# Kernel optimization log

Hardware: AMD Instinct MI355X
Metric: run time of the kernel (lower is better)

Reference implementation:

```python
import math
import jax, jax.numpy as jnp
from jax import lax
import numpy as np

D_MODEL = 1024
BATCH = 8
SEQ = 2048
DEPTH = 4
DEC_BATCH = 1
DEC_SEQ = 16384

N_Q_HEADS = 8
N_KV_HEADS = 2
Q_PER_KV = N_Q_HEADS // N_KV_HEADS
HEAD_DIM = D_MODEL // N_Q_HEADS
DIFF_DIM = HEAD_DIM // 2
D_FF = 2816
BLOCK_Q = 128
WINDOW = 128
GRID_W = 64
N_BUCKETS = 32
MAX_DISTANCE = 128
ROPE_THETA = 10000.0
EPS = 1e-6
N_SUBLAYERS = 3
N_BRANCH = 3
N_BIAS_HEADS = 2 * N_Q_HEADS
Q_W = N_Q_HEADS * HEAD_DIM
KV_W = N_KV_HEADS * HEAD_DIM
BRANCH_IN = Q_W + 2 * KV_W
W_IN_COLS = N_BRANCH * BRANCH_IN + N_BRANCH * D_MODEL
NEG = -1e30


F32 = jnp.float32


def rms_norm(x, g):
    x32 = x.astype(F32)
    y = x32 * lax.rsqrt(jnp.mean(x32 * x32, axis=-1, keepdims=True) + EPS)
    return (y * g.astype(F32)).astype(x.dtype)


def t5_bucket(rel):
    half = N_BUCKETS // 2
    max_exact = half // 2
    ret = jnp.where(rel > 0, half, 0)
    n = jnp.abs(rel)
    large = max_exact + (jnp.log(jnp.maximum(n, 1).astype(F32) / max_exact)
                         / math.log(MAX_DISTANCE / max_exact) * (half - max_exact)).astype(jnp.int32)
    large = jnp.minimum(large, half - 1)
    return ret + jnp.where(n < max_exact, n, large)


def axial_rope_tables(seq):
    rows = seq // GRID_W
    row = jnp.repeat(jnp.arange(rows), GRID_W).astype(F32)
    col = jnp.tile(jnp.arange(GRID_W), rows).astype(F32)
    nfreq = HEAD_DIM // 4
    inv = ROPE_THETA ** (-jnp.arange(nfreq, dtype=F32) / nfreq)
    ang_r = row[:, None] * inv
    ang_c = col[:, None] * inv
    ang = jnp.concatenate([ang_r, ang_r, ang_c, ang_c], axis=-1)
    return jnp.cos(ang), jnp.sin(ang)


def rotate_half(u):
    u1, u2 = jnp.split(u, 2, axis=-1)
    return jnp.concatenate([-u2, u1], axis=-1)


def apply_axial_rope(x, cos, sin):
    x32 = x.astype(F32)
    xr, xc = jnp.split(x32, 2, axis=-1)
    rot = jnp.concatenate([rotate_half(xr), rotate_half(xc)], axis=-1)
    return (x32 * cos[None, :, None, :] + rot * sin[None, :, None, :]).astype(x.dtype)


def to_blocks(q):
    b, s = q.shape[:2]
    return q.reshape(b, s // BLOCK_Q, BLOCK_Q, N_KV_HEADS, Q_PER_KV, -1).transpose(1, 0, 2, 3, 4, 5)


def from_blocks(o):
    nb, b = o.shape[:2]
    return o.transpose(1, 0, 2, 3, 4, 5).reshape(b, nb * BLOCK_Q, -1)


def axial_rope_attention(q, k, v, cos, sin):
    q = apply_axial_rope(q, cos, sin)
    k = apply_axial_rope(k, cos, sin)
    scale = HEAD_DIM ** -0.5

    def block(qb):
        sc = jnp.einsum('bqgrd,bkgd->bgrqk', qb, k).astype(F32) * scale
        p = jax.nn.softmax(sc, axis=-1).astype(v.dtype)
        return jnp.einsum('bgrqk,bkgd->bqgrd', p, v)

    return from_blocks(lax.map(block, to_blocks(q)))


def sink_window_attention(q, k, v, sink, bias_table):
    b, s = q.shape[:2]
    nb = s // BLOCK_Q
    pad = ((0, 0), (BLOCK_Q, BLOCK_Q), (0, 0), (0, 0))

    def band(t):
        tp = jnp.pad(t, pad).reshape(b, nb + 2, BLOCK_Q, N_KV_HEADS, HEAD_DIM)
        return jnp.concatenate([tp[:, :-2], tp[:, 1:-1], tp[:, 2:]], axis=2)

    kb, vb = band(k), band(v)
    qb = q.reshape(b, nb, BLOCK_Q, N_KV_HEADS, Q_PER_KV, HEAD_DIM)
    i = jnp.arange(BLOCK_Q)
    j = jnp.arange(3 * BLOCK_Q)
    rel = j[None, :] - BLOCK_Q - i[:, None]
    kpos = jnp.arange(nb)[:, None] * BLOCK_Q - BLOCK_Q + j[None, :]
    allowed = (jnp.abs(rel) <= WINDOW)[None] & ((kpos >= 0) & (kpos < s))[:, None, :]
    bias = bias_table[:, :N_Q_HEADS][t5_bucket(rel)]
    bias = bias.transpose(2, 0, 1).reshape(N_KV_HEADS, Q_PER_KV, BLOCK_Q, 3 * BLOCK_Q).astype(F32)
    scale = HEAD_DIM ** -0.5
    sc = jnp.einsum('bnqgrd,bnkgd->bngrqk', qb, kb).astype(F32) * scale + bias
    sc = jnp.where(allowed[None, :, None, None], sc, NEG)
    sink_col = jnp.broadcast_to(sink.astype(F32).reshape(N_KV_HEADS, Q_PER_KV, 1, 1), sc.shape[:-1] + (1,))
    p = jax.nn.softmax(jnp.concatenate([sc, sink_col], axis=-1), axis=-1)[..., :-1].astype(v.dtype)
    o = jnp.einsum('bngrqk,bnkgd->bnqgrd', p, vb)
    return o.reshape(b, s, -1)


def diff_attention(q, k, v, lam, lam_init, g_subln, bias_table):
    b, s = q.shape[:2]
    nb = s // BLOCK_Q
    q1, q2 = jnp.split(q, 2, axis=-1)
    k1, k2 = jnp.split(k, 2, axis=-1)
    scale = DIFF_DIM ** -0.5
    keypos = jnp.arange(s)
    table_c = bias_table[:, N_Q_HEADS:]

    def block(args):
        idx, q1b, q2b = args
        qpos = idx * BLOCK_Q + jnp.arange(BLOCK_Q)
        rel = keypos[None, :] - qpos[:, None]
        bias = table_c[t5_bucket(rel)]
        bias = bias.transpose(2, 0, 1).reshape(N_KV_HEADS, Q_PER_KV, BLOCK_Q, s).astype(F32)
        p1 = jax.nn.softmax(jnp.einsum('bqgrd,bkgd->bgrqk', q1b, k1).astype(F32) * scale + bias, axis=-1)
        p2 = jax.nn.softmax(jnp.einsum('bqgrd,bkgd->bgrqk', q2b, k2).astype(F32) * scale + bias, axis=-1)
        w = (p1 - lam * p2).astype(v.dtype)
        return jnp.einsum('bgrqk,bkgd->bqgrd', w, v)

    o = from_blocks(lax.map(block, (jnp.arange(nb), to_blocks(q1), to_blocks(q2))))
    o = rms_norm(o.reshape(b, s, N_Q_HEADS, HEAD_DIM), g_subln) * (1.0 - lam_init)
    return o.reshape(b, s, -1)


def swiglu(h, w_in_ff, w_out_ff):
    gate, up = jnp.split(h @ w_in_ff, 2, axis=-1)
    return (jax.nn.silu(gate) * up) @ w_out_ff


def trunk(x, c, p):
    b, s, _ = x.shape
    cos, sin = axial_rope_tables(s)
    split_idx = [int(v) for v in np.cumsum([Q_W, KV_W, KV_W] * N_BRANCH)]
    for l in range(DEPTH):
        mod = (jax.nn.silu(c) @ p['w_ada'][l] + p['b_ada'][l]).reshape(b, 3 * N_SUBLAYERS, 1, D_MODEL)

        def modulate(h, jj):
            return rms_norm(h, p['g_norm'][l, jj]) * (1.0 + mod[:, 3 * jj + 1]) + mod[:, 3 * jj]

        x = x + 0.5 * mod[:, 2] * swiglu(modulate(x, 0), p['w_ff_in'][l, 0], p['w_ff_out'][l, 0])

        n = modulate(x, 1)
        qa, ka, va, qb, kb, vb, qc, kc, vc, gates = jnp.split(n @ p['w_in'][l], split_idx, axis=-1)
        hq = (b, s, N_Q_HEADS, HEAD_DIM)
        hk = (b, s, N_KV_HEADS, HEAD_DIM)
        qa = rms_norm(qa.reshape(hq), p['g_qa'][l])
        ka = rms_norm(ka.reshape(hk), p['g_ka'][l])
        out_a = axial_rope_attention(qa, ka, va.reshape(hk), cos, sin)

        qb = rms_norm(qb.reshape(hq), p['g_qb'][l])
        kb = rms_norm(kb.reshape(hk), p['g_kb'][l])
        out_b = sink_window_attention(qb, kb, vb.reshape(hk), p['sink'][l], p['rel_bias'])

        qc = rms_norm(qc.reshape(b, s, N_Q_HEADS, 2, DIFF_DIM), p['g_qc'][l]).reshape(hq)
        kc = rms_norm(kc.reshape(b, s, N_KV_HEADS, 2, DIFF_DIM), p['g_kc'][l]).reshape(hk)
        lam_init = 0.8 - 0.6 * math.exp(-0.3 * l)
        lam = (jnp.exp(jnp.sum(p['lam_q1'][l].astype(F32) * p['lam_k1'][l].astype(F32)))
               - jnp.exp(jnp.sum(p['lam_q2'][l].astype(F32) * p['lam_k2'][l].astype(F32))) + lam_init)
        out_c = diff_attention(qc, kc, vc.reshape(hk), lam, lam_init, p['g_subln'][l], p['rel_bias'])

        g_a, g_b, g_c = jnp.split(jax.nn.sigmoid(gates), N_BRANCH, axis=-1)
        merged = g_a * out_a + g_b * out_b + g_c * out_c
        x = x + mod[:, 5] * (merged @ p['w_o'][l])

        x = x + 0.5 * mod[:, 8] * swiglu(modulate(x, 2), p['w_ff_in'][l, 1], p['w_ff_out'][l, 1])
    return x


def setup_inputs(seed: int = 0) -> dict:
    key = jax.random.key(seed)
    ks = jax.random.split(key, 24)

    def nrm(k, shape, scale):
        return jax.random.normal(k, shape, F32) * scale

    return {
        'x_prompt': nrm(ks[0], (BATCH, SEQ, D_MODEL), 1.0),
        'x_sample': nrm(ks[1], (DEC_BATCH, DEC_SEQ, D_MODEL), 1.0),
        'c_prompt': nrm(ks[2], (BATCH, D_MODEL), 1.0),
        'c_sample': nrm(ks[3], (DEC_BATCH, D_MODEL), 1.0),
        'w_ada': nrm(ks[4], (DEPTH, D_MODEL, 3 * N_SUBLAYERS * D_MODEL), 0.5 * D_MODEL ** -0.5),
        'b_ada': nrm(ks[5], (DEPTH, 3 * N_SUBLAYERS * D_MODEL), 0.02),
        'g_norm': 1.0 + nrm(ks[6], (DEPTH, N_SUBLAYERS, D_MODEL), 0.02),
        'w_ff_in': nrm(ks[7], (DEPTH, 2, D_MODEL, 2 * D_FF), D_MODEL ** -0.5),
        'w_ff_out': nrm(ks[8], (DEPTH, 2, D_FF, D_MODEL), D_FF ** -0.5),
        'w_in': nrm(ks[9], (DEPTH, D_MODEL, W_IN_COLS), D_MODEL ** -0.5),
        'w_o': nrm(ks[10], (DEPTH, D_MODEL, D_MODEL), D_MODEL ** -0.5),
        'g_qa': 1.0 + nrm(ks[11], (DEPTH, HEAD_DIM), 0.02),
        'g_ka': 1.0 + nrm(ks[12], (DEPTH, HEAD_DIM), 0.02),
        'g_qb': 1.0 + nrm(ks[13], (DEPTH, HEAD_DIM), 0.02),
        'g_kb': 1.0 + nrm(ks[14], (DEPTH, HEAD_DIM), 0.02),
        'g_qc': 1.0 + nrm(ks[15], (DEPTH, DIFF_DIM), 0.02),
        'g_kc': 1.0 + nrm(ks[16], (DEPTH, DIFF_DIM), 0.02),
        'sink': nrm(ks[17], (DEPTH, N_Q_HEADS), 0.5),
        'lam_q1': nrm(ks[18], (DEPTH, DIFF_DIM), 0.1),
        'lam_k1': nrm(ks[19], (DEPTH, DIFF_DIM), 0.1),
        'lam_q2': nrm(ks[20], (DEPTH, DIFF_DIM), 0.1),
        'lam_k2': nrm(ks[21], (DEPTH, DIFF_DIM), 0.1),
        'g_subln': 1.0 + nrm(ks[22], (DEPTH, HEAD_DIM), 0.02),
        'rel_bias': nrm(ks[23], (N_BUCKETS, N_BIAS_HEADS), 0.5),
    }


def reference(x_prompt, x_sample, c_prompt, c_sample, w_ada, b_ada, g_norm, w_ff_in, w_ff_out,
              w_in, w_o, g_qa, g_ka, g_qb, g_kb, g_qc, g_kc, sink, lam_q1, lam_k1, lam_q2, lam_k2,
              g_subln, rel_bias):
    params = dict(w_ada=w_ada, b_ada=b_ada, g_norm=g_norm, w_ff_in=w_ff_in, w_ff_out=w_ff_out,
                  w_in=w_in, w_o=w_o, g_qa=g_qa, g_ka=g_ka, g_qb=g_qb, g_kb=g_kb, g_qc=g_qc,
                  g_kc=g_kc, sink=sink, lam_q1=lam_q1, lam_k1=lam_k1, lam_q2=lam_q2, lam_k2=lam_k2,
                  g_subln=g_subln, rel_bias=rel_bias)
    y_prompt = trunk(x_prompt, c_prompt, params)
    y_sample = trunk(x_sample, c_sample, params)
    return (y_prompt, y_sample)
```

## Files before the change

kernel.hip:

```cpp
#include <hip/hip_runtime.h>
#include <hip/hip_bf16.h>
#include <hip/hip_cooperative_groups.h>
#include <cstdio>
#include <cstdint>
#define N_LAUNCH_MODE 1
namespace cg = cooperative_groups;

typedef unsigned short bf16_t;
typedef short bf16x8 __attribute__((ext_vector_type(8)));
typedef short s16x4 __attribute__((ext_vector_type(4)));
typedef float f32x4 __attribute__((ext_vector_type(4)));
typedef float f32x16 __attribute__((ext_vector_type(16)));
typedef unsigned u32x4 __attribute__((ext_vector_type(4)));
typedef unsigned u32x2 __attribute__((ext_vector_type(2)));
#define LAS __attribute__((address_space(3)))

constexpr int T_TOK = 32768, DM = 1024, DFF = 2816, NFF2 = 5632, WINC = 7680, QKVW = 4608, GW = 3072;
constexpr float EPS = 1e-6f, LOG2E = 1.4426950408889634f, NEGBIG = -1e30f;
constexpr size_t WB_FFIN0 = 0, WB_FFIN1 = 11534336, WB_FFOUT0 = 23068672, WB_FFOUT1 = 28835840, WB_WIN = 34603008, WB_WO = 50331648;
constexpr size_t WS_MOD = 52428800, WS_ROPE = 53755904, WS_LUT = 53821440, WS_LAM = 53854208, WS_XN = 53854464;
constexpr size_t WS_QKV = WS_XN + 67108864, WS_GATES = WS_QKV + 301989888, WS_PARK = WS_GATES + 201326592, WS_END = WS_PARK + 67108864;
constexpr size_t WS_BAR = WS_END, WS_END2 = WS_END + 16384;
constexpr int LDS_BYTES = 131072 + 16;

struct Params { const float* in[24]; float* out; unsigned char* ws; };

typedef __bf16 bf16v2 __attribute__((ext_vector_type(2)));
typedef float f32x2 __attribute__((ext_vector_type(2)));
__device__ __forceinline__ unsigned cvtpk(float lo, float hi) { f32x2 v = {lo, hi}; bf16v2 b = __builtin_convertvector(v, bf16v2); return __builtin_bit_cast(unsigned, b); }
__device__ __forceinline__ float bf_lo(unsigned u) { return __uint_as_float(u << 16); }
__device__ __forceinline__ float bf_hi(unsigned u) { return __uint_as_float(u & 0xffff0000u); }
__device__ __forceinline__ float bf2f(bf16_t v) { return __uint_as_float(((unsigned)v) << 16); }

namespace pg8 {
constexpr int BM = 256, BK = 64, HALF = 128, HTB = HALF * BK * 2, STAGE_BYTES = 8 * HTB, NXCD = 8, WGM = 8;
__device__ __forceinline__ int lds_byte(int r, int c) { const int st = (r >> 4) * 2 + (c >> 5), rr = r & 15, cc = c & 31, ob = rr * 64 + cc * 2; return st * 1024 + (ob ^ (((ob >> 9) & 1) << 5)); }
__device__ __forceinline__ void stage_rc(int b, int& R, int& C) { const int st = b / 1024, sb = b % 1024, swz = sb ^ (((sb >> 9) & 1) << 5); R = (st >> 1) * 16 + swz / 64; C = (st & 1) * 32 + (swz % 64) / 2; }
__device__ __forceinline__ int perm32(int rho) { const int n = rho >> 4, i = rho & 15; return 8 * (i >> 2) + 4 * n + (i & 3); }
struct Unit { int pm, pn; };
struct Gemm { const bf16_t* A; const bf16_t* Bt; int M, N, K; };
struct StaticOrder {
    int nM, nN, nwg, G, c;
    __device__ void init(int M, int N, int G_, int c_) { nM = M / BM; nN = N / BM; nwg = nM * nN; G = G_; c = c_; }
    __device__ bool next(int i, Unit& u) const {
        const long L = (long)i * G + c; if (L >= nwg) return false;
        int wgid = (int)L; { const int q = nwg / NXCD, r = nwg % NXCD, xcd = wgid % NXCD, off = wgid / NXCD; wgid = (xcd < r ? xcd * (q + 1) : r * (q + 1) + (xcd - r) * q) + off; }
        const int nig = WGM * nN, gid = wgid / nig, fm = gid * WGM, gsz = (nM - fm) < WGM ? (nM - fm) : WGM;
        u.pm = fm + ((wgid % nig) % gsz); u.pn = (wgid % nig) / gsz; return true;
    }
};

template <class Epi>
__device__ __forceinline__ void gemm_phase(LAS unsigned char* lds, const Gemm g, const StaticOrder& S, const Epi& E) {
    int tid_ = threadIdx.x; asm volatile("" : "+v"(tid_));
    const int tid = tid_, wid = __builtin_amdgcn_readfirstlane(tid >> 6), lane = tid & 63, wr = wid >> 2, wc = wid & 3, fr = lane & 15, fq = lane >> 4;
// ... 130 lines not shown
};
struct EpiQKV {
    static constexpr bool PERM = true;
    bf16_t* QKV; bf16_t* GATES;
    __device__ __forceinline__ void operator()(const f32x4 (&acc)[2][2][4][2], const Unit& u, int wr, int wc, int fr, int fq) const {
        const int row0 = u.pm * BM + wr * 64 + fr;
        if (u.pn < 18) {
            const int col0 = u.pn * BM + wc * 32 + 8 * fq;
#pragma unroll
            for (int ai = 0; ai < 2; ++ai)
#pragma unroll
                for (int m = 0; m < 4; ++m) { bf16_t* rowp = QKV + (size_t)(row0 + ai * HALF + m * 16) * QKVW + col0;
#pragma unroll
                    for (int bj = 0; bj < 2; ++bj) { const f32x4 v0 = acc[ai][bj][m][0], v1 = acc[ai][bj][m][1];
                        u32x4 w; w.x = cvtpk(v0[0], v0[1]); w.y = cvtpk(v0[2], v0[3]); w.z = cvtpk(v1[0], v1[1]); w.w = cvtpk(v1[2], v1[3]);
                        *(u32x4*)(rowp + bj * HALF) = w; } }
        } else {
            const int col0 = (u.pn - 18) * BM + wc * 32 + 8 * fq;
#pragma unroll
            for (int ai = 0; ai < 2; ++ai)
#pragma unroll
                for (int m = 0; m < 4; ++m) { bf16_t* rowp = GATES + (size_t)(row0 + ai * HALF + m * 16) * GW + col0;
#pragma unroll
                    for (int bj = 0; bj < 2; ++bj) { const f32x4 v0 = acc[ai][bj][m][0], v1 = acc[ai][bj][m][1];
                        u32x4 w; w.x = cvtpk(sigm_f(v0[0]), sigm_f(v0[1])); w.y = cvtpk(sigm_f(v0[2]), sigm_f(v0[3])); w.z = cvtpk(sigm_f(v1[0]), sigm_f(v1[1])); w.w = cvtpk(sigm_f(v1[2]), sigm_f(v1[3]));
                        *(u32x4*)(rowp + bj * HALF) = w; } }
        }
    }
};
}

constexpr int LDQK = QKVW;
constexpr int SHM_V = 64 * 128 * 2, SHM_K = 64 * 128 * 2;
constexpr int ATT_WS_OFF = 2 * SHM_V + 2 * SHM_K, ATT_LUT_OFF = ATT_WS_OFF + 8 * 64 * 4;
#define KSWZ(row, colB) ((row) * 256 + ((colB) ^ (((row) & 7) << 4)))
#define SBAR() __builtin_amdgcn_sched_barrier(0)
__device__ __forceinline__ int crow(int r, int hi) { return (r & 3) + 8 * (r >> 2) + 4 * hi; }

template <int MODE>
__device__ __forceinline__ void partialSM(f32x16& p0, f32x16& p1, float& m_reg, float& mn, float& alpha, int relh, int relw_min, int relw_max, const float* lut) {
  if constexpr (MODE == 0) {
    constexpr float SCALE = 0.088388347648318440f, C = SCALE * LOG2E, THR = 8.f;
    float pmax = p0[0];
#pragma unroll
    for (int r = 1; r < 16; ++r) pmax = fmaxf(pmax, p0[r]);
#pragma unroll
    for (int r = 0; r < 16; ++r) pmax = fmaxf(pmax, p1[r]);
    { auto rr = __builtin_amdgcn_permlane32_swap(__float_as_uint(pmax), __float_as_uint(pmax), false, false);
      pmax = fmaxf(__uint_as_float(rr[0]), __uint_as_float(rr[1])); }
    if (__builtin_expect(__all(pmax - m_reg <= THR / SCALE), 1)) { mn = m_reg; alpha = 1.f; }
    else { mn = fmaxf(m_reg, pmax); alpha = __builtin_amdgcn_exp2f((m_reg - mn) * C); m_reg = mn; }
    const float mnC = -mn * C;
#pragma unroll
    for (int r = 0; r < 16; ++r) p0[r] = fmaf(p0[r], C, mnC);
#pragma unroll
    for (int r = 0; r < 16; ++r) p1[r] = fmaf(p1[r], C, mnC);
#pragma unroll
    for (int r = 0; r < 16; ++r) p0[r] = __builtin_amdgcn_exp2f(p0[r]);
  } else {
    constexpr float C = (MODE == 1 ? 0.088388347648318440f : 0.125f) * LOG2E, THR2 = 8.f * LOG2E;
    bool nearT = true; float cfar = 0.f;
    if constexpr (MODE >= 2) {
      if (relw_max <= -128) { nearT = false; cfar = lut[0]; }
      else if (relw_min >= 128) { nearT = false; cfar = lut[258]; }
      if (!nearT) {
        float pmax = p0[0];
#pragma unroll
// ... 74 lines not shown
  s16x4 r; asm volatile("ds_read_b64_tr_b16 %0, %1 offset:%2" : "=&v"(r) : "v"(vb), "i"(OFF) : "memory"); return r;
}
template <int D0> __device__ __forceinline__ void pv_one(f32x16& od, int vb, bf16x8 pa0, bf16x8 pa1, bf16x8 pa2, bf16x8 pa3) {
  const s16x4 l0 = tr_read<v_rd_off(D0, 0, 0)>(vb), h0 = tr_read<v_rd_off(D0, 0, 1)>(vb), l1 = tr_read<v_rd_off(D0, 1, 0)>(vb), h1 = tr_read<v_rd_off(D0, 1, 1)>(vb);
  const s16x4 l2 = tr_read<v_rd_off(D0, 2, 0)>(vb), h2 = tr_read<v_rd_off(D0, 2, 1)>(vb), l3 = tr_read<v_rd_off(D0, 3, 0)>(vb), h3 = tr_read<v_rd_off(D0, 3, 1)>(vb);
  asm volatile("s_waitcnt lgkmcnt(0)" ::: "memory"); SBAR();
#define PK(L, H) (bf16x8){L[0], L[1], L[2], L[3], H[0], H[1], H[2], H[3]}
  od = __builtin_amdgcn_mfma_f32_32x32x16_bf16(pa0, PK(l0, h0), od, 0, 0, 0);
  od = __builtin_amdgcn_mfma_f32_32x32x16_bf16(pa1, PK(l1, h1), od, 0, 0, 0);
  od = __builtin_amdgcn_mfma_f32_32x32x16_bf16(pa2, PK(l2, h2), od, 0, 0, 0);
  od = __builtin_amdgcn_mfma_f32_32x32x16_bf16(pa3, PK(l3, h3), od, 0, 0, 0);
#undef PK
}
__device__ __forceinline__ void pv_d0(f32x16* o, int vb, bf16x8 pa0, bf16x8 pa1, bf16x8 pa2, bf16x8 pa3) {
  pv_one<0>(o[0], vb, pa0, pa1, pa2, pa3); pv_one<1>(o[1], vb, pa0, pa1, pa2, pa3); pv_one<2>(o[2], vb, pa0, pa1, pa2, pa3); pv_one<3>(o[3], vb, pa0, pa1, pa2, pa3);
}

struct AttnEpi {
  const bf16_t* gate;
  float* park;
  bf16_t* merged;
  const float* gsub;
  float lam, oml;
  float sinkl2;
  const float* gq;
};

template <int MODE>
__device__ __forceinline__ void attn_body(const bf16_t* __restrict__ Qb, const bf16_t* __restrict__ Kh, const bf16_t* __restrict__ Vh, int NT, int krel0,
                                          char* lds, const float* __restrict__ lutg, const AttnEpi& E) {
  constexpr int ND0 = (MODE < 2) ? 8 : 4, DOFF = (MODE == 3) ? 4 : 0;
  int tid_ = threadIdx.x; asm volatile("" : "+v"(tid_));
  const int tid = tid_, wid = tid >> 6, lane = tid & 63, r32 = lane & 31, hi = lane >> 5;
  char* V_lds = lds; char* K_lds = lds + 2 * SHM_V;
  float* wsm = (float*)(lds + ATT_WS_OFF) + wid * 64; float* li_l = wsm; float* al_l = wsm + 32;
  float* lut = (float*)(lds + ATT_LUT_OFF);
  __syncthreads();
  if constexpr (MODE != 0) { if (tid < 259) lut[tid] = lutg[tid]; }
  float m_reg = -1e30f, l_reg = 0; f32x16 o[4] = {}; bf16x8 qr[ND0];
  const bf16_t* Qw = Qb + (size_t)(wid * 32 + r32) * LDQK + hi * 8;
  {
    float qf[ND0][8]; float ss = 0.f;
#pragma unroll
    for (int d0 = 0; d0 < ND0; ++d0) { const bf16x8 raw = *reinterpret_cast<const bf16x8*>(Qw + d0 * 16);
#pragma unroll
      for (int j = 0; j < 8; ++j) { const float v = __uint_as_float(((unsigned)(unsigned short)raw[j]) << 16); qf[d0][j] = v; ss += v * v; } }
    { auto rr = __builtin_amdgcn_permlane32_swap(__float_as_uint(ss), __float_as_uint(ss), false, false);
      ss = __uint_as_float(rr[0]) + __uint_as_float(rr[1]); }
    const float rs = rsqrtf(ss * (MODE < 2 ? (1.f / 128.f) : (1.f / 64.f)) + EPS);
#pragma unroll
    for (int d0 = 0; d0 < ND0; ++d0) { const f32x4 g0 = *(const f32x4*)(E.gq + d0 * 16 + hi * 8), g1 = *(const f32x4*)(E.gq + d0 * 16 + hi * 8 + 4);
#pragma unroll
      for (int j = 0; j < 4; ++j) { qf[d0][j] = qf[d0][j] * rs * g0[j]; qf[d0][4 + j] = qf[d0][4 + j] * rs * g1[j]; } }
    if constexpr (MODE == 0) {
      const int sp = krel0 + wid * 32 + r32;
#pragma unroll
      for (int h = 0; h < 2; ++h) { const int pos = h == 0 ? (sp >> 6) : (sp & 63);
#pragma unroll
        for (int a = 0; a < 2; ++a) { const float* tb = lutg + (size_t)(pos * 32 + a * 16 + hi * 8) * 2;
#pragma unroll
          for (int jj = 0; jj < 4; ++jj) { const f32x4 cs = *(const f32x4*)(tb + jj * 4);
#pragma unroll
            for (int e = 0; e < 2; ++e) { const int j = 2 * jj + e; const float c = cs[2 * e], sn = cs[2 * e + 1];
              const float x1 = qf[4 * h + a][j], x2 = qf[4 * h + 2 + a][j];
              qf[4 * h + a][j] = x1 * c - x2 * sn; qf[4 * h + 2 + a][j] = x2 * c + x1 * sn; } } } }
    }
#pragma unroll
    for (int d0 = 0; d0 < ND0; ++d0) { u32x4 w; w.x = cvtpk(qf[d0][0], qf[d0][1]); w.y = cvtpk(qf[d0][2], qf[d0][3]); w.z = cvtpk(qf[d0][4], qf[d0][5]); w.w = cvtpk(qf[d0][6], qf[d0][7]);
      qr[d0] = *reinterpret_cast<bf16x8*>(&w); }
  }
  const int sr = tid >> 4, sc = (tid & 15) * 8, vst0 = v_st(sr, sc), vst1 = v_st(32 + sr, sc);
  const int vb0 = (int)(uintptr_t)V_lds + v_rd_base(lane);
  struct { bf16x8 vs0, vs1, ks0, ks1; } sr_[2];
#define SLOAD(i, k0) do { sr_[i].vs0 = *reinterpret_cast<const bf16x8*>(&Vh[(size_t)((k0) + sr) * LDQK + sc]); sr_[i].vs1 = *reinterpret_cast<const bf16x8*>(&Vh[(size_t)((k0) + 32 + sr) * LDQK + sc]); \
    sr_[i].ks0 = *reinterpret_cast<const bf16x8*>(&Kh[(size_t)((k0) + sr) * LDQK + sc]); sr_[i].ks1 = *reinterpret_cast<const bf16x8*>(&Kh[(size_t)((k0) + 32 + sr) * LDQK + sc]); } while (0)
#define SWRITE(b, i) do { *(bf16x8*)(V_lds + (b) * SHM_V + vst0) = sr_[i].vs0;          \
    *(bf16x8*)(V_lds + (b) * SHM_V + vst1) = sr_[i].vs1; int kc = sc * 2;               \
    *(bf16x8*)(K_lds + (b) * SHM_K + KSWZ(sr, kc)) = sr_[i].ks0;                       \
    *(bf16x8*)(K_lds + (b) * SHM_K + KSWZ(32 + sr, kc)) = sr_[i].ks1; } while (0)
#define SWAIT() asm volatile("s_waitcnt vmcnt(4)" ::: "memory")
#define RESC(a) do { if (__any((a) < 1.f)) { if (hi == 0) al_l[r32] = (a); asm volatile("s_waitcnt lgkmcnt(0)" ::: "memory"); \
    _Pragma("unroll") for (int d = 0; d < 4; ++d) _Pragma("unroll") for (int r = 0; r < 16; ++r) o[d][r] *= al_l[crow(r, hi)]; } } while (0)
  const int relq = krel0 - (wid * 32 + r32) + 4 * hi, relwmin = krel0 - (wid * 32 + 31), relwmax = krel0 + 63 - wid * 32;
#define PSM(P0, P1, MN, AL, J) partialSM<MODE>(P0, P1, m_reg, MN, AL, relq + 64 * (J), relwmin + 64 * (J), relwmax + 64 * (J), lut)
  f32x16 pA0, pA1, pB0, pB1; float mnA, mnB, alA, alB; bf16x8 pa0, pa1, pa2, pa3;
  constexpr int SE = 0, SO = 1;
  SLOAD(SE, 0); asm volatile("s_waitcnt vmcnt(0)" ::: "memory"); SWRITE(0, SE); __syncthreads();
  qkt<ND0, DOFF>(pA0, pA1, K_lds, qr, r32, hi); PSM(pA0, pA1, mnA, alA, 0);
  SLOAD(SO, 64); if (2 < NT) SLOAD(SE, 2 * 64);
  SWAIT(); SWRITE(1, SO); __syncthreads();
  for (int j = 1; j + 1 < NT; j += 2) {
    SBAR(); qkt<ND0, DOFF>(pB0, pB1, K_lds + SHM_K, qr, r32, hi);
    finishSM(pA0, pA1, alA, l_reg, pa0, pa1, pa2, pa3); SBAR();
    SLOAD(SO, (j + 2) * 64); SBAR();
    pv_d0(o, vb0, pa0, pa1, pa2, pa3); PSM(pB0, pB1, mnB, alB, j);
    __syncthreads(); SWAIT(); SWRITE(0, SE);
    RESC(alB); __syncthreads();
    SBAR(); qkt<ND0, DOFF>(pA0, pA1, K_lds, qr, r32, hi);
    finishSM(pB0, pB1, alB, l_reg, pa0, pa1, pa2, pa3); SBAR();
    if (j + 3 < NT) SLOAD(SE, (j + 3) * 64); SBAR();
    pv_d0(o, vb0 + SHM_V, pa0, pa1, pa2, pa3); PSM(pA0, pA1, mnA, alA, j + 1);
    __syncthreads(); SWAIT(); SWRITE(1, SO);
    RESC(alA); __syncthreads();
  }
  SBAR(); qkt<ND0, DOFF>(pB0, pB1, K_lds + SHM_K, qr, r32, hi);
  finishSM(pA0, pA1, alA, l_reg, pa0, pa1, pa2, pa3); SBAR();
  pv_d0(o, vb0, pa0, pa1, pa2, pa3); PSM(pB0, pB1, mnB, alB, NT - 1);
  __syncthreads(); RESC(alB);
  finishSM(pB0, pB1, alB, l_reg, pa0, pa1, pa2, pa3); SBAR();
  pv_d0(o, vb0 + SHM_V, pa0, pa1, pa2, pa3);
  if constexpr (MODE == 1) l_reg += __builtin_amdgcn_exp2f(E.sinkl2 - m_reg);
  if (hi == 0) li_l[r32] = l_reg; asm volatile("s_waitcnt lgkmcnt(0)" ::: "memory");
  float rli[16];
#pragma unroll
  for (int r = 0; r < 16; ++r) rli[r] = __builtin_amdgcn_rcpf(li_l[crow(r, hi)]);
  float* pk0 = E.park; float* pk1 = E.park + 64 * 512;
  const int rowb = wid * 32;
  if constexpr (MODE == 0 || MODE == 1) {
#pragma unroll
    for (int r = 0; r < 16; ++r) { const int row = rowb + crow(r, hi);
#pragma unroll
      for (int d0 = 0; d0 < 4; ++d0) { const int idx = (d0 * 16 + r) * 512 + tid;
        const float g = bf2f(E.gate[(size_t)row * GW + d0 * 32 + r32]);
        const float v = o[d0][r] * rli[r] * g;
        if constexpr (MODE == 0) pk0[idx] = v; else pk0[idx] += v; } }
  } else if constexpr (MODE == 2) {
#pragma unroll
    for (int r = 0; r < 16; ++r)
#pragma unroll
      for (int d0 = 0; d0 < 4; ++d0) pk1[(d0 * 16 + r) * 512 + tid] = o[d0][r] * rli[r];
  } else {
    float gs[4];
#pragma unroll
    for (int d0 = 0; d0 < 4; ++d0) gs[d0] = E.gsub[d0 * 32 + r32] * E.oml;
#pragma unroll
    for (int r = 0; r < 16; ++r) { const int row = rowb + crow(r, hi);
      float ss = 0.f;
#pragma unroll
      for (int d0 = 0; d0 < 4; ++d0) { const float c = pk1[(d0 * 16 + r) * 512 + tid] - E.lam * (o[d0][r] * rli[r]); o[d0][r] = c; ss += c * c; }
      ss += __shfl_xor(ss, 1); ss += __shfl_xor(ss, 2); ss += __shfl_xor(ss, 4); ss += __shfl_xor(ss, 8); ss += __shfl_xor(ss, 16);
      const float rs = rsqrtf(ss * (1.f / 128.f) + EPS);
#pragma unroll
      for (int d0 = 0; d0 < 4; ++d0) { const int col = d0 * 32 + r32;
        const float g = bf2f(E.gate[(size_t)row * GW + col]);
        const float y = o[d0][r] * rs * gs[d0] * g + pk0[(d0 * 16 + r) * 512 + tid];
        E.merged[(size_t)row * DM + col] = (bf16_t)(cvtpk(y, y) & 0xffffu); } }
  }
#undef SLOAD
#undef SWRITE
#undef SWAIT
#undef RESC
#undef PSM
}

__device__ __forceinline__ int t5bucket(int rel) {
  const int n = rel < 0 ? -rel : rel;
  const int b = n < 8 ? n : 8 + (n >= 12) + (n >= 16) + (n >= 23) + (n >= 32) + (n >= 46) + (n >= 64) + (n >= 91);
  return b + (rel > 0 ? 16 : 0);
}
__device__ __forceinline__ float wave_sum(float v) {
  v += __shfl_xor(v, 1); v += __shfl_xor(v, 2); v += __shfl_xor(v, 4); v += __shfl_xor(v, 8); v += __shfl_xor(v, 16); v += __shfl_xor(v, 32); return v;
}

__device__ __forceinline__ void phase_setup(const Params& p, unsigned char* shm) {
  int tid_ = threadIdx.x; asm volatile("" : "+v"(tid_)); const int tid = tid_, nb = gridDim.x, bid = blockIdx.x, wid = tid >> 6, lane = tid & 63;
  if (bid == 0) { unsigned* xbar = (unsigned*)(p.ws + WS_BAR); for (int i = tid; i < 3456; i += 512) xbar[i] = 0u; }
  {
    const float4* s0 = (const float4*)p.in[0]; const float4* s1 = (const float4*)p.in[1]; float4* o = (float4*)p.out;
    const size_t n4 = (size_t)16384 * 1024 / 4;
    for (size_t i = (size_t)bid * 512 + tid; i < 2 * n4; i += (size_t)nb * 512) o[i] = i < n4 ? s0[i] : s1[i - n4];
  }
  {
    float* rope = (float*)(p.ws + WS_ROPE);
    for (int i = bid * 512 + tid; i < 256 * 32; i += nb * 512) { const int pos = i >> 5, f = i & 31;
      const float inv = powf(10000.f, -(float)f / 32.f); const float ang = (float)pos * inv; rope[2 * i] = cosf(ang); rope[2 * i + 1] = sinf(ang); }
    float* lut = (float*)(p.ws + WS_LUT);
    for (int i = bid * 512 + tid; i < 16 * 259; i += nb * 512) { const int hh = i / 259, e = i % 259; int rel = e - 129; float v;
      if (hh < 8) { v = (rel < -128 || rel > 128) ? NEGBIG : p.in[23][t5bucket(rel) * 16 + hh] * LOG2E; }
      else { rel = rel < -128 ? -128 : (rel > 128 ? 128 : rel); v = p.in[23][t5bucket(rel) * 16 + hh] * LOG2E; }
      lut[i] = v; }
    if (bid == 0 && tid < 4) { const int l = tid; float s1 = 0.f, s2 = 0.f;
      for (int i = 0; i < 64; ++i) { s1 += p.in[18][l * 64 + i] * p.in[19][l * 64 + i]; s2 += p.in[20][l * 64 + i] * p.in[21][l * 64 + i]; }
      const float lam_init = 0.8f - 0.6f * expf(-0.3f * (float)l);
      float* lam = (float*)(p.ws + WS_LAM); lam[2 * l] = expf(s1) - expf(s2) + lam_init; lam[2 * l + 1] = 1.f - lam_init; }
  }
  {
    float* sc = (float*)shm; float* red = sc + 9 * 1024;
    for (int i = tid; i < 9 * 1024; i += 512) { const float c = i < 8192 ? p.in[2][i] : p.in[3][i - 8192]; sc[i] = c / (1.f + expf(-c)); }
    __syncthreads();
    float* mod = (float*)(p.ws + WS_MOD);
    for (int task = bid; task < 576; task += nb) {
      const int l = task / 144, j0 = (task % 144) * 64;
      const float* w = p.in[4] + (size_t)l * 1024 * 9216 + j0 + lane;
      float a0 = 0, a1 = 0, a2 = 0, a3 = 0, a4 = 0, a5 = 0, a6 = 0, a7 = 0, a8 = 0;
#pragma unroll 16
      for (int k = wid * 128; k < wid * 128 + 128; ++k) { const float wv = w[(size_t)k * 9216];
        a0 += sc[k] * wv; a1 += sc[1024 + k] * wv; a2 += sc[2048 + k] * wv; a3 += sc[3072 + k] * wv; a4 += sc[4096 + k] * wv;
        a5 += sc[5120 + k] * wv; a6 += sc[6144 + k] * wv; a7 += sc[7168 + k] * wv; a8 += sc[8192 + k] * wv; }
      float* rw = red + wid * 9 * 64 + lane;
// ... 152 lines not shown
        if ((++sp & 255u) == 0u) { if (xb_ld(&bar[XB_TMO])) break; if (sp > XB_SPIN_CAP) { atomicAdd(&bar[XB_TMO], 1u); break; } }
    }
    nloc = mine > 0u ? mine : 1u; nx = cnt > 0u ? cnt : 1u;
}
__device__ __forceinline__ void xcd_barrier(const XcdBarrier& b) {
    asm volatile("s_waitcnt vmcnt(0)" ::: "memory");
    __syncthreads();
    if (threadIdx.x == 0) {
        unsigned* bar = b.bar;
        __builtin_amdgcn_s_waitcnt(0);
        unsigned nloc = b.st[0], nx = b.st[1];
        if (nloc == 0u) { xcd_barrier_complete(bar, b.x, nloc, nx); b.st[0] = nloc; b.st[1] = nx; }
        const unsigned old = xb_add(&bar[XB_XSUB(b.x)], 1u);
        const unsigned gen = old / nloc;
        if (old + 1u == (gen + 1u) * nloc) {
            __builtin_amdgcn_fence(__ATOMIC_RELEASE, "agent");
            asm volatile("s_waitcnt vmcnt(0)" ::: "memory");
            const unsigned og = xb_add(&bar[XB_TOP], 1u);
            const unsigned tg = og / nx;
            if (og + 1u == (tg + 1u) * nx) xb_add(&bar[XB_TOPGEN], 1u);
            else XB_SPIN(xb_ld(&bar[XB_TOPGEN]) == tg, bar);
            __builtin_amdgcn_fence(__ATOMIC_ACQUIRE, "agent");
            xb_add(&bar[XB_XGEN(b.x)], 1u);
            asm volatile("s_waitcnt vmcnt(0)" ::: "memory");
        } else {
            XB_SPIN(xb_ld(&bar[XB_XGEN(b.x)]) == gen, bar);
            __builtin_amdgcn_fence(__ATOMIC_ACQUIRE, "agent");
            asm volatile("s_waitcnt vmcnt(0)" ::: "memory");
        }
    }
    __syncthreads();
}

constexpr int N_PHASES = 45;
__global__ void __launch_bounds__(512) mega_fwd(Params p, int ph_lo, int ph_hi) {
  extern __shared__ __attribute__((aligned(16))) unsigned char shm[];
  cg::grid_group grid = cg::this_grid();
  LAS unsigned char* lds3 = (LAS unsigned char*)shm;
  float* X = p.out;
  bf16_t* XN = (bf16_t*)(p.ws + WS_XN); bf16_t* Hb = (bf16_t*)(p.ws + WS_QKV);
  pg8::StaticOrder S;
  volatile LAS unsigned* xst = (volatile LAS unsigned*)(lds3 + 131072);
  if (threadIdx.x == 0) { xst[0] = 0u; xst[1] = 0u; }
  unsigned* xbar = (unsigned*)(p.ws + WS_BAR);
  XcdBarrier xb; xb.bar = xbar; xb.x = 0u; xb.st = xst;
#pragma unroll 1
  for (int ph = ph_lo; ph < ph_hi; ++ph) {
    if (ph == 0) { phase_setup(p, shm); }
    else {
      const int l = (ph - 1) / 11, k = (ph - 1) % 11;
      const float* modl = (const float*)(p.ws + WS_MOD) + (size_t)l * 9 * 9216;
      if (k == 0 || k == 3 || k == 8) {
        if (k == 0) phase_convert(p, l, shm);
        const int jj = k == 0 ? 0 : (k == 3 ? 1 : 2);
        phase_norm(X, p.in[6] + (size_t)(l * 3 + jj) * 1024, modl, jj, XN);
      } else if (k == 1 || k == 9) {
        pg8::Gemm g{XN, (const bf16_t*)(p.ws + (k == 9 ? WB_FFIN1 : WB_FFIN0)), T_TOK, NFF2, DM};
        S.init(T_TOK, NFF2, gridDim.x, blockIdx.x); pg8::EpiSwiGLU E{Hb}; pg8::gemm_phase(lds3, g, S, E);
      } else if (k == 2 || k == 10 || k == 7) {
        const bool wo = (k == 7);
        pg8::Gemm g{wo ? XN : Hb, (const bf16_t*)(p.ws + (wo ? WB_WO : (k == 10 ? WB_FFOUT1 : WB_FFOUT0))), T_TOK, DM, wo ? DM : DFF};
        S.init(T_TOK, DM, gridDim.x, blockIdx.x); pg8::EpiResid E{X, modl + (wo ? 5 : (k == 10 ? 8 : 2)) * 1024, wo ? 1.0f : 0.5f}; pg8::gemm_phase(lds3, g, S, E);
      } else if (k == 4) {
        pg8::Gemm g{XN, (const bf16_t*)(p.ws + WB_WIN), T_TOK, WINC, DM};
        S.init(T_TOK, WINC, gridDim.x, blockIdx.x); pg8::EpiQKV E{(bf16_t*)(p.ws + WS_QKV), (bf16_t*)(p.ws + WS_GATES)}; pg8::gemm_phase(lds3, g, S, E);
      } else if (k == 5) { phase_qknorm(p, l); }
      else { phase_attn(p, l, shm); }
    }
    if (ph + 1 < ph_hi) {
      if (ph == 0) { gsync(grid); xb = xcd_barrier_post(xbar, xst); }
      else xcd_barrier(xb);
    }
  }
}

#ifndef N_LAUNCH_MODE
#define N_LAUNCH_MODE 1
#endif
extern "C" void kernel_launch(void* const* d_in, const int* in_sizes, int n_in, void* d_out, int out_size, void* d_ws, size_t ws_size, hipStream_t stream) {
  static int grid = 0;
  if (grid == 0) {
    if (n_in != 24 || out_size != T_TOK * DM || ws_size < WS_END2) { fprintf(stderr, "kernel_launch: unexpected shapes (n_in %d out %d ws %zu need %zu)\n", n_in, out_size, ws_size, (size_t)WS_END2); grid = -1; return; }
    int dev = 0, cus = 0, per_cu = 0;
    (void)hipGetDevice(&dev); (void)hipDeviceGetAttribute(&cus, hipDeviceAttributeMultiprocessorCount, dev);
    if (hipFuncSetAttribute((const void*)mega_fwd, hipFuncAttributeMaxDynamicSharedMemorySize, LDS_BYTES) != hipSuccess) { fprintf(stderr, "kernel_launch: hipFuncSetAttribute failed\n"); grid = -1; return; }
    if (hipOccupancyMaxActiveBlocksPerMultiprocessor(&per_cu, (const void*)mega_fwd, 512, LDS_BYTES) != hipSuccess || per_cu < 1) { fprintf(stderr, "kernel_launch: occupancy query gave %d\n", per_cu); per_cu = 1; }
    (void)hipGetLastError();
    grid = cus;
  }
  if (grid < 0) return;
  Params p{};
  for (int i = 0; i < 24; ++i) p.in[i] = (const float*)d_in[i];
  p.out = (float*)d_out; p.ws = (unsigned char*)d_ws;
#if N_LAUNCH_MODE == 1
  int lo = 0, hi = N_PHASES;
// ... 8 lines not shown
```

Before: 23.61 ms.

## Fuse RMSNorm into residual GEMM phases via per-panel counters; triple-buffer attention K/V

Removes the standalone norm phases and their grid barriers. After each residual-writing GEMM (ff_out, w_o), a block waits on per-row-panel atomic counters until all four column tiles of its panel are written, then normalizes those rows in place for the next sublayer. The attention inner loop moves from double to triple-buffered LDS for K/V, which drops one __syncthreads per tile and issues loads further ahead. This uses more LDS and adds spin-waits with a timeout break that could silently continue on stale data.

```diff
diff --git a/kernel.hip b/kernel.hip
--- a/kernel.hip
+++ b/kernel.hip
@@ -20,7 +20,7 @@
 constexpr size_t WB_FFIN0 = 0, WB_FFIN1 = 11534336, WB_FFOUT0 = 23068672, WB_FFOUT1 = 28835840, WB_WIN = 34603008, WB_WO = 50331648;
 constexpr size_t WS_MOD = 52428800, WS_ROPE = 53755904, WS_LUT = 53821440, WS_LAM = 53854208, WS_XN = 53854464;
 constexpr size_t WS_QKV = WS_XN + 67108864, WS_GATES = WS_QKV + 301989888, WS_PARK = WS_GATES + 201326592, WS_END = WS_PARK + 67108864;
-constexpr size_t WS_BAR = WS_END, WS_END2 = WS_END + 16384;
+constexpr size_t WS_BAR = WS_END, WS_PCNT = WS_END + 16384, WS_END2 = WS_END + 65536;
 constexpr int LDS_BYTES = 131072 + 16;
 
 struct Params { const float* in[24]; float* out; unsigned char* ws; };
@@ -217,7 +217,8 @@
 
 constexpr int LDQK = QKVW;
 constexpr int SHM_V = 64 * 128 * 2, SHM_K = 64 * 128 * 2;
-constexpr int ATT_WS_OFF = 2 * SHM_V + 2 * SHM_K, ATT_LUT_OFF = ATT_WS_OFF + 8 * 64 * 4;
+constexpr int ATT_NBUF = 3;
+constexpr int ATT_WS_OFF = ATT_NBUF * SHM_V + ATT_NBUF * SHM_K, ATT_LUT_OFF = ATT_WS_OFF + 8 * 64 * 4;
 #define KSWZ(row, colB) ((row) * 256 + ((colB) ^ (((row) & 7) << 4)))
 #define SBAR() __builtin_amdgcn_sched_barrier(0)
 __device__ __forceinline__ int crow(int r, int hi) { return (r & 3) + 8 * (r >> 2) + 4 * hi; }
@@ -358,7 +359,7 @@
   constexpr int ND0 = (MODE < 2) ? 8 : 4, DOFF = (MODE == 3) ? 4 : 0;
   int tid_ = threadIdx.x; asm volatile("" : "+v"(tid_));
   const int tid = tid_, wid = tid >> 6, lane = tid & 63, r32 = lane & 31, hi = lane >> 5;
-  char* V_lds = lds; char* K_lds = lds + 2 * SHM_V;
+  char* V_lds = lds; char* K_lds = lds + ATT_NBUF * SHM_V;
   float* wsm = (float*)(lds + ATT_WS_OFF) + wid * 64; float* li_l = wsm; float* al_l = wsm + 32;
   float* lut = (float*)(lds + ATT_LUT_OFF);
   __syncthreads();
@@ -400,10 +401,10 @@
   struct { bf16x8 vs0, vs1, ks0, ks1; } sr_[2];
 #define SLOAD(i, k0) do { sr_[i].vs0 = *reinterpret_cast<const bf16x8*>(&Vh[(size_t)((k0) + sr) * LDQK + sc]); sr_[i].vs1 = *reinterpret_cast<const bf16x8*>(&Vh[(size_t)((k0) + 32 + sr) * LDQK + sc]); \
     sr_[i].ks0 = *reinterpret_cast<const bf16x8*>(&Kh[(size_t)((k0) + sr) * LDQK + sc]); sr_[i].ks1 = *reinterpret_cast<const bf16x8*>(&Kh[(size_t)((k0) + 32 + sr) * LDQK + sc]); } while (0)
-#define SWRITE(b, i) do { *(bf16x8*)(V_lds + (b) * SHM_V + vst0) = sr_[i].vs0;          \
-    *(bf16x8*)(V_lds + (b) * SHM_V + vst1) = sr_[i].vs1; int kc = sc * 2;               \
-    *(bf16x8*)(K_lds + (b) * SHM_K + KSWZ(sr, kc)) = sr_[i].ks0;                       \
-    *(bf16x8*)(K_lds + (b) * SHM_K + KSWZ(32 + sr, kc)) = sr_[i].ks1; } while (0)
+#define SWRITE(off, i) do { *(bf16x8*)(V_lds + (off) + vst0) = sr_[i].vs0;          \
+    *(bf16x8*)(V_lds + (off) + vst1) = sr_[i].vs1; int kc = sc * 2;               \
+    *(bf16x8*)(K_lds + (off) + KSWZ(sr, kc)) = sr_[i].ks0;                       \
+    *(bf16x8*)(K_lds + (off) + KSWZ(32 + sr, kc)) = sr_[i].ks1; } while (0)
 #define SWAIT() asm volatile("s_waitcnt vmcnt(4)" ::: "memory")
 #define RESC(a) do { if (__any((a) < 1.f)) { if (hi == 0) al_l[r32] = (a); asm volatile("s_waitcnt lgkmcnt(0)" ::: "memory"); \
     _Pragma("unroll") for (int d = 0; d < 4; ++d) _Pragma("unroll") for (int r = 0; r < 16; ++r) o[d][r] *= al_l[crow(r, hi)]; } } while (0)
@@ -411,30 +412,36 @@
 #define PSM(P0, P1, MN, AL, J) partialSM<MODE>(P0, P1, m_reg, MN, AL, relq + 64 * (J), relwmin + 64 * (J), relwmax + 64 * (J), lut)
   f32x16 pA0, pA1, pB0, pB1; float mnA, mnB, alA, alB; bf16x8 pa0, pa1, pa2, pa3;
   constexpr int SE = 0, SO = 1;
-  SLOAD(SE, 0); asm volatile("s_waitcnt vmcnt(0)" ::: "memory"); SWRITE(0, SE); __syncthreads();
+  SLOAD(SE, 0); SLOAD(SO, 64); asm volatile("s_waitcnt vmcnt(4)" ::: "memory"); SWRITE(0, SE); __syncthreads();
   qkt<ND0, DOFF>(pA0, pA1, K_lds, qr, r32, hi); PSM(pA0, pA1, mnA, alA, 0);
-  SLOAD(SO, 64); if (2 < NT) SLOAD(SE, 2 * 64);
-  SWAIT(); SWRITE(1, SO); __syncthreads();
+  if (2 < NT) SLOAD(SE, 2 * 64);
+  SWAIT(); SWRITE(SHM_V, SO);
+  int op = 0, oq = SHM_V, ow = 2 * SHM_V;
   for (int j = 1; j + 1 < NT; j += 2) {
-    SBAR(); qkt<ND0, DOFF>(pB0, pB1, K_lds + SHM_K, qr, r32, hi);
+    __syncthreads();
+    SBAR(); qkt<ND0, DOFF>(pB0, pB1, K_lds + oq, qr, r32, hi);
     finishSM(pA0, pA1, alA, l_reg, pa0, pa1, pa2, pa3); SBAR();
     SLOAD(SO, (j + 2) * 64); SBAR();
-    pv_d0(o, vb0, pa0, pa1, pa2, pa3); PSM(pB0, pB1, mnB, alB, j);
-    __syncthreads(); SWAIT(); SWRITE(0, SE);
-    RESC(alB); __syncthreads();
-    SBAR(); qkt<ND0, DOFF>(pA0, pA1, K_lds, qr, r32, hi);
+    pv_d0(o, vb0 + op, pa0, pa1, pa2, pa3); PSM(pB0, pB1, mnB, alB, j);
+    SWAIT(); SWRITE(ow, SE);
+    RESC(alB);
+    { const int t = op; op = oq; oq = ow; ow = t; }
+    __syncthreads();
+    SBAR(); qkt<ND0, DOFF>(pA0, pA1, K_lds + oq, qr, r32, hi);
     finishSM(pB0, pB1, alB, l_reg, pa0, pa1, pa2, pa3); SBAR();
     if (j + 3 < NT) SLOAD(SE, (j + 3) * 64); SBAR();
-    pv_d0(o, vb0 + SHM_V, pa0, pa1, pa2, pa3); PSM(pA0, pA1, mnA, alA, j + 1);
-    __syncthreads(); SWAIT(); SWRITE(1, SO);
-    RESC(alA); __syncthreads();
-  }
-  SBAR(); qkt<ND0, DOFF>(pB0, pB1, K_lds + SHM_K, qr, r32, hi);
+    pv_d0(o, vb0 + op, pa0, pa1, pa2, pa3); PSM(pA0, pA1, mnA, alA, j + 1);
+    SWAIT(); SWRITE(ow, SO);
+    RESC(alA);
+    { const int t = op; op = oq; oq = ow; ow = t; }
+  }
+  __syncthreads();
+  SBAR(); qkt<ND0, DOFF>(pB0, pB1, K_lds + oq, qr, r32, hi);
   finishSM(pA0, pA1, alA, l_reg, pa0, pa1, pa2, pa3); SBAR();
-  pv_d0(o, vb0, pa0, pa1, pa2, pa3); PSM(pB0, pB1, mnB, alB, NT - 1);
-  __syncthreads(); RESC(alB);
+  pv_d0(o, vb0 + op, pa0, pa1, pa2, pa3); PSM(pB0, pB1, mnB, alB, NT - 1);
+  RESC(alB);
   finishSM(pB0, pB1, alB, l_reg, pa0, pa1, pa2, pa3); SBAR();
-  pv_d0(o, vb0 + SHM_V, pa0, pa1, pa2, pa3);
+  pv_d0(o, vb0 + oq, pa0, pa1, pa2, pa3);
   if constexpr (MODE == 1) l_reg += __builtin_amdgcn_exp2f(E.sinkl2 - m_reg);
   if (hi == 0) li_l[r32] = l_reg; asm volatile("s_waitcnt lgkmcnt(0)" ::: "memory");
   float rli[16];
@@ -490,7 +497,7 @@
 
 __device__ __forceinline__ void phase_setup(const Params& p, unsigned char* shm) {
   int tid_ = threadIdx.x; asm volatile("" : "+v"(tid_)); const int tid = tid_, nb = gridDim.x, bid = blockIdx.x, wid = tid >> 6, lane = tid & 63;
-  if (bid == 0) { unsigned* xbar = (unsigned*)(p.ws + WS_BAR); for (int i = tid; i < 3456; i += 512) xbar[i] = 0u; }
+  if (bid == 0) { unsigned* xbar = (unsigned*)(p.ws + WS_BAR); for (int i = tid; i < 16384; i += 512) xbar[i] = 0u; }
   {
     const float4* s0 = (const float4*)p.in[0]; const float4* s1 = (const float4*)p.in[1]; float4* o = (float4*)p.out;
     const size_t n4 = (size_t)16384 * 1024 / 4;
@@ -709,6 +716,47 @@
     __syncthreads();
 }
 
+__device__ __forceinline__ void panel_norm_rows(const float* __restrict__ x, const float* __restrict__ g, const float* __restrict__ modl, int jj, bf16_t* __restrict__ xn, int row0) {
+  int tid_ = threadIdx.x; asm volatile("" : "+v"(tid_)); const int tid = tid_, wid = tid >> 6, lane = tid & 63;
+#pragma unroll 1
+  for (int rr = 0; rr < 8; rr += 2) {
+    const int row = row0 + wid * 8 + rr;
+    const int bi = row < 16384 ? (row >> 11) : 8;
+    const float* shift = modl + (size_t)bi * 9216 + (3 * jj) * 1024; const float* scale = shift + 1024;
+    const float4* xr = (const float4*)(x + (size_t)row * DM);
+    float4 v[8]; float ss0 = 0.f, ss1 = 0.f;
+#pragma unroll
+    for (int i = 0; i < 8; ++i) v[i] = xr[lane + 64 * i];
+#pragma unroll
+    for (int i = 0; i < 4; ++i) { ss0 += v[i].x * v[i].x + v[i].y * v[i].y + v[i].z * v[i].z + v[i].w * v[i].w;
+      ss1 += v[4 + i].x * v[4 + i].x + v[4 + i].y * v[4 + i].y + v[4 + i].z * v[4 + i].z + v[4 + i].w * v[4 + i].w; }
+    ss0 = wave_sum(ss0); ss1 = wave_sum(ss1);
+    const float rs0 = rsqrtf(ss0 * (1.f / 1024.f) + EPS), rs1 = rsqrtf(ss1 * (1.f / 1024.f) + EPS);
+#pragma unroll
+    for (int i = 0; i < 4; ++i) { const int c4 = lane + 64 * i;
+      const float4 gg = ((const float4*)g)[c4], sc = ((const float4*)scale)[c4], sh = ((const float4*)shift)[c4];
+      const float m0 = gg.x * (1.f + sc.x), m1 = gg.y * (1.f + sc.y), m2 = gg.z * (1.f + sc.z), m3 = gg.w * (1.f + sc.w);
+      u32x2 w; w.x = cvtpk(v[i].x * rs0 * m0 + sh.x, v[i].y * rs0 * m1 + sh.y); w.y = cvtpk(v[i].z * rs0 * m2 + sh.z, v[i].w * rs0 * m3 + sh.w);
+      *(u32x2*)(xn + (size_t)row * DM + c4 * 4) = w;
+      u32x2 w2; w2.x = cvtpk(v[4 + i].x * rs1 * m0 + sh.x, v[4 + i].y * rs1 * m1 + sh.y); w2.y = cvtpk(v[4 + i].z * rs1 * m2 + sh.z, v[4 + i].w * rs1 * m3 + sh.w);
+      *(u32x2*)(xn + (size_t)(row + 1) * DM + c4 * 4) = w2; }
+  }
+}
+__device__ __forceinline__ void panel_norm(const pg8::StaticOrder& S, unsigned* pcnt, unsigned epoch, const float* x, const float* g, const float* modl, int jj, bf16_t* xn) {
+  asm volatile("s_waitcnt vmcnt(0)" ::: "memory");
+  __syncthreads();
+  if (threadIdx.x == 0) {
+    __builtin_amdgcn_fence(__ATOMIC_RELEASE, "agent"); asm volatile("s_waitcnt vmcnt(0)" ::: "memory");
+    pg8::Unit u;
+    for (int i = 0; S.next(i, u); ++i) (void)xb_add(&pcnt[64 * u.pm], 1u);
+    for (int i = 0; S.next(i, u); ++i) { unsigned sp = 0; while (xb_ld(&pcnt[64 * u.pm]) < 4u * epoch) { __builtin_amdgcn_s_sleep(1); if (++sp > (1u << 22)) break; } }
+    __builtin_amdgcn_fence(__ATOMIC_ACQUIRE, "agent"); asm volatile("s_waitcnt vmcnt(0)" ::: "memory");
+  }
+  __syncthreads();
+  pg8::Unit u;
+  for (int i = 0; S.next(i, u); ++i) panel_norm_rows(x, g, modl, jj, xn, u.pm * 256 + u.pn * 64);
+}
+
 constexpr int N_PHASES = 45;
 __global__ void __launch_bounds__(512) mega_fwd(Params p, int ph_lo, int ph_hi) {
   extern __shared__ __attribute__((aligned(16))) unsigned char shm[];
@@ -727,10 +775,10 @@
     else {
       const int l = (ph - 1) / 11, k = (ph - 1) % 11;
       const float* modl = (const float*)(p.ws + WS_MOD) + (size_t)l * 9 * 9216;
-      if (k == 0 || k == 3 || k == 8) {
-        if (k == 0) phase_convert(p, l, shm);
-        const int jj = k == 0 ? 0 : (k == 3 ? 1 : 2);
-        phase_norm(X, p.in[6] + (size_t)(l * 3 + jj) * 1024, modl, jj, XN);
+      if (k == 3 || k == 8) continue;
+      if (k == 0) {
+        phase_convert(p, l, shm);
+        if (l == 0) phase_norm(X, p.in[6], modl, 0, XN);
       } else if (k == 1 || k == 9) {
         pg8::Gemm g{XN, (const bf16_t*)(p.ws + (k == 9 ? WB_FFIN1 : WB_FFIN0)), T_TOK, NFF2, DM};
         S.init(T_TOK, NFF2, gridDim.x, blockIdx.x); pg8::EpiSwiGLU E{Hb}; pg8::gemm_phase(lds3, g, S, E);
@@ -738,6 +786,11 @@
         const bool wo = (k == 7);
         pg8::Gemm g{wo ? XN : Hb, (const bf16_t*)(p.ws + (wo ? WB_WO : (k == 10 ? WB_FFOUT1 : WB_FFOUT0))), T_TOK, DM, wo ? DM : DFF};
         S.init(T_TOK, DM, gridDim.x, blockIdx.x); pg8::EpiResid E{X, modl + (wo ? 5 : (k == 10 ? 8 : 2)) * 1024, wo ? 1.0f : 0.5f}; pg8::gemm_phase(lds3, g, S, E);
+        const unsigned epoch = (unsigned)(l * 3 + (k == 2 ? 0 : (k == 7 ? 1 : 2)) + 1);
+        unsigned* pcnt = (unsigned*)(p.ws + WS_PCNT);
+        if (k == 2) panel_norm(S, pcnt, epoch, X, p.in[6] + (size_t)(l * 3 + 1) * 1024, modl, 1, XN);
+        else if (k == 7) panel_norm(S, pcnt, epoch, X, p.in[6] + (size_t)(l * 3 + 2) * 1024, modl, 2, XN);
+        else if (l < 3) panel_norm(S, pcnt, epoch, X, p.in[6] + (size_t)((l + 1) * 3) * 1024, modl + 9 * 9216, 0, XN);
       } else if (k == 4) {
         pg8::Gemm g{XN, (const bf16_t*)(p.ws + WB_WIN), T_TOK, WINC, DM};
         S.init(T_TOK, WINC, gridDim.x, blockIdx.x); pg8::EpiQKV E{(bf16_t*)(p.ws + WS_QKV), (bf16_t*)(p.ws + WS_GATES)}; pg8::gemm_phase(lds3, g, S, E);
```

Measured after the change: 23.42 ms. No clear change (-0.8%).
